# Performance work log

Measured on AMD Instinct MI355X. Metric: run time of the kernel, lower is better.

Reference implementation:

```python
import jax, jax.numpy as jnp
from jax import lax
import numpy as np

D_MODEL = 1024
BATCH = 8
SEQ = 2048
DEPTH = 4
DEC_BATCH = 128
DEC_SEQ = 8
PAST_LEN = 16384

N_MIXERS = 2
D_FF = 2816
EXPAND = 2
D_INNER = EXPAND * D_MODEL
SSD_HEAD_DIM = 64
SSD_HEADS = D_INNER // SSD_HEAD_DIM
SSD_GROUPS = 4
HEADS_PER_GROUP = SSD_HEADS // SSD_GROUPS
D_STATE = 128
CONV_W = 4
CONV_DIM = D_INNER + 2 * SSD_GROUPS * D_STATE
IN_DIM = D_INNER + CONV_DIM + SSD_HEADS
SSD_CHUNK = 128
POOL_WINDOWS = (2, 4, 8, 16)
POOL_GROUPS = len(POOL_WINDOWS)
POOL_GW = D_MODEL // POOL_GROUPS
POOL_BUF = max(POOL_WINDOWS) - 1
N_MEM = 256
MEM_HEADS = 4
MEM_HEAD_DIM = D_MODEL // MEM_HEADS
N_SSD_LAYERS = (DEPTH + 1) // 2
N_POOL_LAYERS = DEPTH // 2
EPS = 1e-5


def _rms(x, g):
    xf = x.astype(jnp.float32)
    r = lax.rsqrt(jnp.mean(xf * xf, axis=-1, keepdims=True) + EPS)
    return (xf * r * g.astype(jnp.float32)).astype(x.dtype)


def _swiglu(u, wg, wu, wd):
    return (jax.nn.silu(u @ wg) * (u @ wu)) @ wd


def _ssd_scan(x, dt, a, bm, cm, h0):
    Bsz, L = x.shape[0], x.shape[1]
    q = SSD_CHUNK if L % SSD_CHUNK == 0 else L
    nc = L // q
    x = x.reshape(Bsz, nc, q, SSD_GROUPS, HEADS_PER_GROUP, SSD_HEAD_DIM)
    dt = dt.reshape(Bsz, nc, q, SSD_GROUPS, HEADS_PER_GROUP)
    bm = bm.reshape(Bsz, nc, q, SSD_GROUPS, D_STATE)
    cm = cm.reshape(Bsz, nc, q, SSD_GROUPS, D_STATE)
    acs = jnp.cumsum(dt * a.reshape(SSD_GROUPS, HEADS_PER_GROUP), axis=2)
    xdt = x * dt[..., None]
    causal = jnp.tril(jnp.ones((q, q), dtype=bool))[:, :, None, None]
    seg = acs[:, :, :, None] - acs[:, :, None, :]
    decay = jnp.exp(jnp.where(causal, seg, -jnp.inf))
    cb = jnp.einsum('bcqgn,bckgn->bcqkg', cm, bm)
    y_diag = jnp.einsum('bcqkgh,bckghp->bcqghp', cb[..., None] * decay, xdt)
    decay_to_end = jnp.exp(acs[:, :, -1:] - acs)
    states = jnp.einsum('bcqgn,bcqgh,bcqghp->bcghpn', bm, decay_to_end, xdt)
    chunk_decay = jnp.exp(acs[:, :, -1])

    def step(h, inp):
        st, dec = inp
        return h * dec[..., None, None] + st, h

    h_init = h0.reshape(Bsz, SSD_GROUPS, HEADS_PER_GROUP, SSD_HEAD_DIM, D_STATE)
    h_final, h_prev = lax.scan(step, h_init, (jnp.moveaxis(states, 1, 0), jnp.moveaxis(chunk_decay, 1, 0)))
    h_prev = jnp.moveaxis(h_prev, 0, 1)
    y_off = jnp.einsum('bcqgn,bcghpn,bcqgh->bcqghp', cm, h_prev, jnp.exp(acs))
    y = (y_diag + y_off).reshape(Bsz, L, SSD_HEADS, SSD_HEAD_DIM)
    return y, h_final.reshape(Bsz, SSD_HEADS, SSD_HEAD_DIM, D_STATE)


def _ssd_mixer(u, conv_buf, ssm_state, in_w, conv_w, conv_b, dt_bias, a_log, d_skip, norm_w, out_w):
    Bsz, L, _ = u.shape
    zxbcdt = u @ in_w
    z = zxbcdt[..., :D_INNER]
    xbc = zxbcdt[..., D_INNER:D_INNER + CONV_DIM]
    dt_raw = zxbcdt[..., D_INNER + CONV_DIM:]
    xx = jnp.concatenate([conv_buf.astype(xbc.dtype), xbc], axis=1)
    conv = conv_b + sum(xx[:, k:k + L] * conv_w[k] for k in range(CONV_W))
    xbc = jax.nn.silu(conv)
    new_conv = xx[:, L:].astype(conv_buf.dtype)
    gn = SSD_GROUPS * D_STATE
    xs = xbc[..., :D_INNER].reshape(Bsz, L, SSD_HEADS, SSD_HEAD_DIM).astype(jnp.float32)
    bm = xbc[..., D_INNER:D_INNER + gn].reshape(Bsz, L, SSD_GROUPS, D_STATE).astype(jnp.float32)
    cm = xbc[..., D_INNER + gn:].reshape(Bsz, L, SSD_GROUPS, D_STATE).astype(jnp.float32)
    dt = jax.nn.softplus(dt_raw.astype(jnp.float32) + dt_bias.astype(jnp.float32))
    a = -jnp.exp(a_log.astype(jnp.float32))
    y, new_ssm = _ssd_scan(xs, dt, a, bm, cm, ssm_state.astype(jnp.float32))
    y = y + xs * d_skip.astype(jnp.float32)[:, None]
    y = y.reshape(Bsz, L, D_INNER) * jax.nn.silu(z.astype(jnp.float32))
    yg = y.reshape(Bsz, L, SSD_GROUPS, D_INNER // SSD_GROUPS)
    yg = yg * lax.rsqrt(jnp.mean(yg * yg, axis=-1, keepdims=True) + EPS)
    y = (yg.reshape(Bsz, L, D_INNER) * norm_w.astype(jnp.float32)).astype(u.dtype)
    return y @ out_w, new_conv, new_ssm.astype(ssm_state.dtype)


def _pool_mixer(u, buf, pos0, pool_w, pool_scale):
    Bsz, L, _ = u.shape
    xx = jnp.concatenate([buf.astype(jnp.float32), u.astype(jnp.float32)], axis=1)
    cs0 = jnp.concatenate([jnp.zeros((Bsz, 1, D_MODEL), jnp.float32), jnp.cumsum(xx, axis=1)], axis=1)
    end = cs0[:, POOL_BUF + 1:]
    pos = (pos0 + jnp.arange(L)).astype(jnp.float32)
    uf = u.astype(jnp.float32)
    outs = []
    for g, w in enumerate(POOL_WINDOWS):
        lo, hi = g * POOL_GW, (g + 1) * POOL_GW
        start = cs0[:, POOL_BUF + 1 - w:POOL_BUF + 1 - w + L, lo:hi]
        cnt = jnp.minimum(pos + 1.0, float(w))[None, :, None]
        mix = (end[..., lo:hi] - start) / cnt - uf[..., lo:hi]
        outs.append(jnp.einsum('bld,de->ble', mix, pool_w[g].astype(jnp.float32)))
    out = (jnp.concatenate(outs, axis=-1) * pool_scale.astype(jnp.float32)).astype(u.dtype)
    return out, xx[:, L:].astype(buf.dtype)


def _mem_kv(mem, g, wk, wv):
    Bsz = mem.shape[0]
    m = _rms(mem, g)
    k = (m @ wk).reshape(Bsz, N_MEM, MEM_HEADS, MEM_HEAD_DIM)
    v = (m @ wv).reshape(Bsz, N_MEM, MEM_HEADS, MEM_HEAD_DIM)
    return k, v


def _cross_attn(u, mk, mv, wq, wo):
    Bsz, L, _ = u.shape
    q = (u @ wq).reshape(Bsz, L, MEM_HEADS, MEM_HEAD_DIM)
    s = jnp.einsum('blhd,bmhd->bhlm', q.astype(jnp.float32), mk.astype(jnp.float32)) * (MEM_HEAD_DIM ** -0.5)
    p = jax.nn.softmax(s, axis=-1).astype(mv.dtype)
    o = jnp.einsum('bhlm,bmhd->blhd', p, mv).reshape(Bsz, L, D_MODEL)
    return o @ wo


def setup_inputs(seed: int = 0) -> dict:
    key = jax.random.key(seed)
    ks = iter(jax.random.split(key, 64))
    f32 = jnp.float32

    def nrm(shape, scale):
        return jax.random.normal(next(ks), shape, f32) * scale

    def gain(shape):
        return 1.0 + 0.05 * jax.random.normal(next(ks), shape, f32)

    dt0 = jnp.exp(jax.random.uniform(next(ks), (N_SSD_LAYERS, SSD_HEADS), f32)
                  * (np.log(0.1) - np.log(0.001)).astype(np.float32) + np.float32(np.log(0.001)))
    dt_bias = dt0 + jnp.log(-jnp.expm1(-dt0))
    a_log = jnp.log(jax.random.uniform(next(ks), (N_SSD_LAYERS, SSD_HEADS), f32, minval=1.0, maxval=16.0))
    return {
        "x_prompt": nrm((BATCH, SEQ, D_MODEL), 1.0),
        "x_sample": nrm((DEC_BATCH, DEC_SEQ, D_MODEL), 1.0),
        "mem_prompt": nrm((BATCH, N_MEM, D_MODEL), 1.0),
        "cache_mem_k": nrm((DEPTH, DEC_BATCH, N_MEM, MEM_HEADS, MEM_HEAD_DIM), 1.0),
        "cache_mem_v": nrm((DEPTH, DEC_BATCH, N_MEM, MEM_HEADS, MEM_HEAD_DIM), 1.0),
        "state_ssm": nrm((N_SSD_LAYERS, DEC_BATCH, SSD_HEADS, SSD_HEAD_DIM, D_STATE), 0.3),
        "state_conv": nrm((N_SSD_LAYERS, DEC_BATCH, CONV_W - 1, CONV_DIM), 1.0),
        "state_pool": nrm((N_POOL_LAYERS, DEC_BATCH, POOL_BUF, D_MODEL), 1.0),
        "norm_ffn1": gain((DEPTH, D_MODEL)),
        "ffn1_w_gate": nrm((DEPTH, D_MODEL, D_FF), D_MODEL ** -0.5),
        "ffn1_w_up": nrm((DEPTH, D_MODEL, D_FF), D_MODEL ** -0.5),
        "ffn1_w_down": nrm((DEPTH, D_FF, D_MODEL), D_FF ** -0.5),
        "norm_mix": gain((DEPTH, D_MODEL)),
        "ssd_in_w": nrm((N_SSD_LAYERS, D_MODEL, IN_DIM), D_MODEL ** -0.5),
        "ssd_conv_w": nrm((N_SSD_LAYERS, CONV_W, CONV_DIM), CONV_W ** -0.5),
        "ssd_conv_b": nrm((N_SSD_LAYERS, CONV_DIM), 0.02),
        "ssd_dt_bias": dt_bias,
        "ssd_a_log": a_log,
        "ssd_d": gain((N_SSD_LAYERS, SSD_HEADS)),
        "ssd_norm_w": gain((N_SSD_LAYERS, D_INNER)),
        "ssd_out_w": nrm((N_SSD_LAYERS, D_INNER, D_MODEL), D_INNER ** -0.5),
        "pool_w": nrm((N_POOL_LAYERS, POOL_GROUPS, POOL_GW, POOL_GW), POOL_GW ** -0.5),
        "pool_scale": gain((N_POOL_LAYERS, D_MODEL)),
        "norm_cross": gain((DEPTH, D_MODEL)),
        "norm_mem": gain((DEPTH, D_MODEL)),
        "xa_wq": nrm((DEPTH, D_MODEL, D_MODEL), D_MODEL ** -0.5),
        "xa_wk": nrm((DEPTH, D_MODEL, D_MODEL), D_MODEL ** -0.5),
        "xa_wv": nrm((DEPTH, D_MODEL, D_MODEL), D_MODEL ** -0.5),
        "xa_wo": nrm((DEPTH, D_MODEL, D_MODEL), D_MODEL ** -0.5),
        "norm_ffn2": gain((DEPTH, D_MODEL)),
        "ffn2_w_gate": nrm((DEPTH, D_MODEL, D_FF), D_MODEL ** -0.5),
        "ffn2_w_up": nrm((DEPTH, D_MODEL, D_FF), D_MODEL ** -0.5),
        "ffn2_w_down": nrm((DEPTH, D_FF, D_MODEL), D_FF ** -0.5),
        "final_norm": gain((D_MODEL,)),
    }


def reference(x_prompt, x_sample, mem_prompt, cache_mem_k, cache_mem_v, state_ssm, state_conv, state_pool,
              norm_ffn1, ffn1_w_gate, ffn1_w_up, ffn1_w_down, norm_mix,
              ssd_in_w, ssd_conv_w, ssd_conv_b, ssd_dt_bias, ssd_a_log, ssd_d, ssd_norm_w, ssd_out_w,
              pool_w, pool_scale, norm_cross, norm_mem, xa_wq, xa_wk, xa_wv, xa_wo,
              norm_ffn2, ffn2_w_gate, ffn2_w_up, ffn2_w_down, final_norm):

    def run_group(x, pos0, conv_in, ssm_in, pool_in, mem_k, mem_v):
        new_conv, new_ssm, new_pool = [], [], []
        for i in range(DEPTH):
            j = i // N_MIXERS
            x = x + 0.5 * _swiglu(_rms(x, norm_ffn1[i]), ffn1_w_gate[i], ffn1_w_up[i], ffn1_w_down[i])
            u = _rms(x, norm_mix[i])
            if i % N_MIXERS == 0:
                out, cs, ss = _ssd_mixer(u, conv_in[j], ssm_in[j], ssd_in_w[j], ssd_conv_w[j], ssd_conv_b[j],
                                         ssd_dt_bias[j], ssd_a_log[j], ssd_d[j], ssd_norm_w[j], ssd_out_w[j])
                new_conv.append(cs)
                new_ssm.append(ss)
            else:
                out, ps = _pool_mixer(u, pool_in[j], pos0, pool_w[j], pool_scale[j])
                new_pool.append(ps)
            x = x + out
            x = x + _cross_attn(_rms(x, norm_cross[i]), mem_k[i], mem_v[i], xa_wq[i], xa_wo[i])
            x = x + 0.5 * _swiglu(_rms(x, norm_ffn2[i]), ffn2_w_gate[i], ffn2_w_up[i], ffn2_w_down[i])
        return _rms(x, final_norm), jnp.stack(new_ssm), jnp.stack(new_conv), jnp.stack(new_pool)

    dt_p = x_prompt.dtype
    conv0 = [jnp.zeros((BATCH, CONV_W - 1, CONV_DIM), dt_p) for _ in range(N_SSD_LAYERS)]
    ssm0 = [jnp.zeros((BATCH, SSD_HEADS, SSD_HEAD_DIM, D_STATE), dt_p) for _ in range(N_SSD_LAYERS)]
    pool0 = [jnp.zeros((BATCH, POOL_BUF, D_MODEL), dt_p) for _ in range(N_POOL_LAYERS)]
    mk_p, mv_p = [], []
    for i in range(DEPTH):
        k_i, v_i = _mem_kv(mem_prompt, norm_mem[i], xa_wk[i], xa_wv[i])
        mk_p.append(k_i)
# ... rest of the reference not shown
```

## Files before the change

kernel.hip:

```cpp
#include <hip/hip_runtime.h>
#include <cstdio>
#include <cstdint>

#define GAS __attribute__((address_space(1)))
#define LAS __attribute__((address_space(3)))
typedef unsigned short bf16_t;
typedef short bf16x8 __attribute__((ext_vector_type(8)));
typedef float f32x4 __attribute__((ext_vector_type(4)));
typedef float f32x2 __attribute__((ext_vector_type(2)));
typedef unsigned u32x4 __attribute__((ext_vector_type(4)));
typedef unsigned u32x2 __attribute__((ext_vector_type(2)));

constexpr int D = 1024, FF = 2816, DI = 2048, CONVD = 3072, NHEAD = 32, HDIM = 64, NST = 128, NGRP = 4;
constexpr int INW = 5152, INP = 5376, ZXP = 5120;
constexpr int MP = 16384, MS = 1024, M = MP + MS;
constexpr int PB = 8, PL = 2048, SB = 128, SL = 8, NMEM = 256;
constexpr float EPS = 1e-5f;

__device__ __forceinline__ unsigned f2bf(float f) { unsigned u = __builtin_bit_cast(unsigned, f); return (u + 0x7fffu + ((u >> 16) & 1u)) >> 16; }
__device__ __forceinline__ float bf2f(unsigned h) { return __builtin_bit_cast(float, h << 16); }
__device__ __forceinline__ unsigned cvt_pk_bf16(float lo, float hi);
__device__ __forceinline__ unsigned pk2(float lo, float hi) { return cvt_pk_bf16(lo, hi); }
typedef __bf16 bf16x2_t __attribute__((ext_vector_type(2)));
__device__ __forceinline__ unsigned cvt_pk_bf16(float lo, float hi) { f32x2 v = {lo, hi}; bf16x2_t b = __builtin_convertvector(v, bf16x2_t); return __builtin_bit_cast(unsigned, b); }
__device__ __forceinline__ float fast_exp(float x) { return __builtin_amdgcn_exp2f(x * 1.4426950408889634f); }
__device__ __forceinline__ float silu_f(float x) { return x * __builtin_amdgcn_rcpf(1.0f + fast_exp(-x)); }
__device__ __forceinline__ float softplus_f(float x) { const float e = fast_exp(x); const float r = (x < -8.f) ? e : __builtin_amdgcn_logf(1.0f + e) * 0.6931471805599453f; return x > 20.f ? x : r; }
__device__ __forceinline__ int opaque(int x) { asm volatile("" : "+v"(x)); return x; }
__device__ __forceinline__ int lane_now() { int l; asm volatile("v_mbcnt_lo_u32_b32 %0, -1, 0\n\tv_mbcnt_hi_u32_b32 %0, -1, %0" : "=v"(l)); return l; }
__device__ __forceinline__ int tid_now(int wave) { return wave * 64 + lane_now(); }
__device__ __forceinline__ float shx(float v, int mask) { return __builtin_bit_cast(float, __builtin_amdgcn_ds_bpermute((lane_now() ^ mask) << 2, __builtin_bit_cast(int, v))); }
__device__ __forceinline__ float shi(float v, int src) { return __builtin_bit_cast(float, __builtin_amdgcn_ds_bpermute(src << 2, __builtin_bit_cast(int, v))); }
__device__ __forceinline__ float shup(float v, int o) { return __builtin_bit_cast(float, __builtin_amdgcn_ds_bpermute(((lane_now() - o) & 63) << 2, __builtin_bit_cast(int, v))); }
__device__ __forceinline__ float wave_sum(float v) {
#pragma unroll
    for (int o = 1; o < 64; o <<= 1) v += shx(v, o);
    return v;
}

namespace pg8 {
#define PG8_LAS __attribute__((address_space(3)))
constexpr int BM = 256, BK = 64, HALF = 128, HTB = HALF * BK * 2  , STAGE_BYTES = 8 * HTB, NXCD = 8, WGM = 8;

__host__ __device__ __forceinline__ int lds_byte(int r, int c) { const int st = (r >> 4) * 2 + (c >> 5), rr = r & 15, cc = c & 31, ob = rr * 64 + cc * 2; return st * 1024 + (ob ^ (((ob >> 9) & 1) << 5)); }
__host__ __device__ __forceinline__ void stage_rc(int b, int& R, int& C) { const int st = b / 1024, sb = b % 1024, swz = sb ^ (((sb >> 9) & 1) << 5); R = (st >> 1) * 16 + swz / 64; C = (st & 1) * 32 + (swz % 64) / 2; }
__host__ __device__ __forceinline__ int perm32(int rho) { const int n = rho >> 4, i = rho & 15; return 8 * (i >> 2) + 4 * n + (i & 3); }

struct Unit { int pm, pn; };
__host__ __device__ __forceinline__ int uni(int x) {
#if defined(__HIP_DEVICE_COMPILE__)
    x = __builtin_amdgcn_readfirstlane(x); asm volatile("" : "+s"(x)); return x;
#else
    return x;
#endif
}
struct Gemm { const bf16_t* A; const bf16_t* Bt; int K, lda, ldb, akoff; };

struct StaticOrder {
    int nM, nN, nwg, G, c;
    __host__ __device__ __forceinline__ void init(int M_, int N_, int G_, int c_) { nM = M_ / BM; nN = N_ / BM; nwg = nM * nN; G = G_; c = c_; }
    __host__ __device__ __forceinline__ bool next(int i, Unit& u) const {
        const long L = (long)i * G + c; if (L >= nwg) return false;
        int wgid = (int)L; { const int q = nwg / NXCD, r = nwg % NXCD, xcd = wgid % NXCD, off = wgid / NXCD; wgid = (xcd < r ? xcd * (q + 1) : r * (q + 1) + (xcd - r) * q) + off; }
        const int nig = WGM * nN, gid = wgid / nig, fm = gid * WGM, rem = wgid % nig;
        if (fm + WGM <= nM) { u.pm = uni(fm + rem % WGM); u.pn = uni(rem / WGM); }
        else { const int g2 = (nM % WGM) ? (nM % WGM) : 1; u.pm = uni(fm + rem % g2); u.pn = uni(rem / g2); }
        return true;
    }
};
struct KvOrder {
    int G, c;
    __host__ __device__ __forceinline__ bool next(int i, Unit& u) const {
        const int L = i * G + c; if (L >= 384) return false;
        const int l = L / 96, r = L % 96, b = r & 7, h = (r >> 3) & 3, ty = r >> 5;
        if (ty == 0) { u.pm = 32 + l * 8 + b; u.pn = l * 8 + h; } else if (ty == 1) { u.pm = 32 + l * 8 + b; u.pn = l * 8 + 4 + h; } else { u.pm = l * 8 + 4 + h; u.pn = 32 + l * 8 + b; }
        u.pm = uni(u.pm); u.pn = uni(u.pn);
        return true;
    }
};


struct EpiGU {
    static constexpr bool PERM = true;
    bf16_t* H;
    __device__ __forceinline__ void operator()(const f32x4 (&acc)[2][2][4][2], const Unit& u, int wr, int wc, int fr, int fq) const {
        const int row0 = u.pm * BM + wr * 64 + fr, col0 = u.pn * HALF + wc * 32 + 8 * fq;
#pragma unroll
        for (int ai = 0; ai < 2; ++ai)
#pragma unroll
            for (int m = 0; m < 4; ++m) {
                bf16_t* p = H + (unsigned)((row0 + ai * HALF + m * 16) * FF + col0);
                const f32x4 g0 = acc[ai][0][m][0], g1 = acc[ai][0][m][1], u0 = acc[ai][1][m][0], u1 = acc[ai][1][m][1];
                u32x4 w;
                w.x = cvt_pk_bf16(silu_f(g0[0]) * u0[0], silu_f(g0[1]) * u0[1]); w.y = cvt_pk_bf16(silu_f(g0[2]) * u0[2], silu_f(g0[3]) * u0[3]);
                w.z = cvt_pk_bf16(silu_f(g1[0]) * u1[0], silu_f(g1[1]) * u1[1]); w.w = cvt_pk_bf16(silu_f(g1[2]) * u1[2], silu_f(g1[3]) * u1[3]);
                *(u32x4*)p = w;
            }
    }
};
struct EpiRes {
    static constexpr bool PERM = false;
    const float* sp; const float* ss; float* X; float alpha; const float* scale;
    __device__ __forceinline__ void operator()(const f32x4 (&acc)[2][2][4][2], const Unit& u, int wr, int wc, int fr, int fq) const {
        const int row0 = u.pm * BM + wr * 64 + fr, col0 = u.pn * BM + wc * 32 + 4 * fq;
        const float* src = (u.pm < MP / BM) ? sp : (ss - (size_t)MP * D);
        f32x4 sc[2][2];
#pragma unroll
        for (int bj = 0; bj < 2; ++bj)
#pragma unroll
            for (int n = 0; n < 2; ++n) { sc[bj][n] = scale ? *(const f32x4*)(scale + col0 + bj * HALF + n * 16) : (f32x4){1.f, 1.f, 1.f, 1.f}; sc[bj][n] = sc[bj][n] * alpha; }
#pragma unroll
        for (int ai = 0; ai < 2; ++ai)
#pragma unroll
            for (int mp = 0; mp < 2; ++mp) {
                f32x4 v[2][2][2];
#pragma unroll
                for (int m2 = 0; m2 < 2; ++m2) { const unsigned off = (unsigned)((row0 + ai * HALF + (2 * mp + m2) * 16) * D + col0);
#pragma unroll
                    for (int bj = 0; bj < 2; ++bj)
#pragma unroll
                        for (int n = 0; n < 2; ++n) v[m2][bj][n] = *(const f32x4*)(src + (off + bj * HALF + n * 16)); }
#pragma unroll
                for (int m2 = 0; m2 < 2; ++m2) { const unsigned off = (unsigned)((row0 + ai * HALF + (2 * mp + m2) * 16) * D + col0);
#pragma unroll
                    for (int bj = 0; bj < 2; ++bj)
#pragma unroll
                        for (int n = 0; n < 2; ++n) *(f32x4*)(X + (off + bj * HALF + n * 16)) = v[m2][bj][n] + acc[ai][bj][2 * mp + m2][n] * sc[bj][n]; }
            }
    }
};
template <class T, class = void> struct epi_groups { static constexpr bool value = false; };
template <class T> struct epi_groups<T, decltype((void)T::GROUPS)> { static constexpr bool value = T::GROUPS; };
struct EpiResG : EpiRes {
    static constexpr bool GROUPS = true;
    const PG8_LAS float* tab;
    __device__ __forceinline__ void rescale_slab(f32x4 (&sa)[2], int gi, int fr) const { const float f = tab[(256 + fr) * 4 + gi]; sa[0] = sa[0] * f; sa[1] = sa[1] * f; }
    __device__ __forceinline__ void rescale(f32x4 (&acc)[2][2][4][2], int gi, int wr, int fr) const {
        const PG8_LAS float* t0 = tab + opaque((wr * 64 + fr) * 4 + gi);
#pragma unroll
        for (int ai = 0; ai < 2; ++ai)
#pragma unroll
            for (int m = 0; m < 4; ++m) {
                const float f = t0[(ai * HALF + m * 16) * 4];
#pragma unroll
                for (int bj = 0; bj < 2; ++bj)
#pragma unroll
                    for (int n = 0; n < 2; ++n) acc[ai][bj][m][n] = acc[ai][bj][m][n] * f;
            }
    }
};
struct EpiBf16 {
    static constexpr bool PERM = true;
    bf16_t* O; int ldc; int dt_tile; float* DT; const float* dt_bias;
    __device__ __forceinline__ void operator()(const f32x4 (&acc)[2][2][4][2], const Unit& u, int wr, int wc, int fr, int fq) const {
        const int row0 = u.pm * BM + wr * 64 + fr;
        if (u.pn == dt_tile) {
            if (wc == 0) {
#pragma unroll
                for (int n = 0; n < 2; ++n) { const f32x4 bv = *(const f32x4*)(dt_bias + 8 * fq + 4 * n);
#pragma unroll
                    for (int ai = 0; ai < 2; ++ai)
#pragma unroll
                        for (int m = 0; m < 4; ++m) { f32x4 v = acc[ai][0][m][n] + bv, o;
#pragma unroll
                            for (int i = 0; i < 4; ++i) o[i] = softplus_f(v[i]);
                            *(f32x4*)(DT + (unsigned)((row0 + ai * HALF + m * 16) * 32 + 8 * fq + 4 * n)) = o; } }
            }
            return;
        }
        const int col0 = u.pn * BM + wc * 32 + 8 * fq;
#pragma unroll
        for (int ai = 0; ai < 2; ++ai)
#pragma unroll
            for (int m = 0; m < 4; ++m) { bf16_t* rowp = O + (unsigned)((row0 + ai * HALF + m * 16) * ldc + col0);
#pragma unroll
                for (int bj = 0; bj < 2; ++bj) { const f32x4 v0 = acc[ai][bj][m][0], v1 = acc[ai][bj][m][1];
                    u32x4 w; w.x = cvt_pk_bf16(v0[0], v0[1]); w.y = cvt_pk_bf16(v0[2], v0[3]); w.z = cvt_pk_bf16(v1[0], v1[1]); w.w = cvt_pk_bf16(v1[2], v1[3]);
                    *(u32x4*)(rowp + bj * HALF) = w; } }
    }
};
struct EpiKV {
    static constexpr bool PERM = false;
    float* outK; float* outV; bf16_t* KB; bf16_t* VT;
    __device__ __forceinline__ void operator()(const f32x4 (&acc)[2][2][4][2], const Unit& u, int wr, int wc, int fr, int fq) const {
        const bool nat = u.pm >= 32;
        const int l = nat ? (u.pm - 32) >> 3 : u.pm >> 3, b = (nat ? u.pm - 32 : u.pn - 32) & 7, j = (nat ? u.pn : u.pm) & 7, h = j & 3;
        const bool wf = nat, wb = !(nat && j >= 4);
        const size_t boff = ((size_t)l * 2048 + b * 256) * D + h * 256;
        float* outp = (j >= 4 ? outV : outK) + boff;
        bf16_t* cp = nat ? KB + boff : VT + (size_t)((l * 8 + b) * 4 + h) * 65536;
        const int dl = wc * 32 + 4 * fq, rpitch = nat ? D : 256;
        int coff[2][2];
#pragma unroll
        for (int bj = 0; bj < 2; ++bj)
#pragma unroll
            for (int n = 0; n < 2; ++n) { const int kc = dl + bj * HALF + n * 16; coff[bj][n] = nat ? kc : ((kc & ~31) | (((kc >> 2) & 3) << 3) | (((kc >> 4) & 1) << 2)); }
#pragma unroll
        for (int ai = 0; ai < 2; ++ai)
#pragma unroll
            for (int m = 0; m < 4; ++m) {
                const int rowoff = (ai * HALF + wr * 64 + m * 16 + fr) * rpitch;
#pragma unroll
                for (int bj = 0; bj < 2; ++bj)
#pragma unroll
                    for (int n = 0; n < 2; ++n) {
                        const f32x4 v = acc[ai][bj][m][n];
                        const unsigned off = (unsigned)(rowoff + coff[bj][n]);
                        if (wf) *(f32x4*)(outp + off) = v;
                        if (wb) { u32x2 w; w.x = cvt_pk_bf16(v[0], v[1]); w.y = cvt_pk_bf16(v[2], v[3]); *(u32x2*)(cp + off) = w; }
                    }
            }
    }
};
constexpr int SLB_OFF = 131072 + 10240;
struct NoSlab { static constexpr bool ON = false; };
template <class E2> struct Slab { static constexpr bool ON = true; E2 e; };
template <class Epi, class Sched, bool ALIGN_EPI = false, bool SP2 = false, class SlabT = NoSlab>
__device__ __forceinline__ void gemm_phase(PG8_LAS unsigned char* lds, const Gemm g, const Sched& S, const Epi& E, int wave_, const SlabT& SL = SlabT{}) {
    static_assert(!SlabT::ON || SP2, "the slab rides in the SP2 schedule only");
    int tid_ = tid_now(wave_);
    const int tid = tid_, wid = __builtin_amdgcn_readfirstlane(tid >> 6), lane = tid & 63, wr = wid >> 2, wc = wid & 3, fr = lane & 15, fq = lane >> 4;
    const int K = g.K, nt = K / BK;
    unsigned voffA[2], voffB[2];
#pragma unroll
    for (int i = 0; i < 2; ++i) { int R, C; stage_rc(tid * 16 + i * 8192, R, C); const int Rb = Epi::PERM ? ((R & ~31) + perm32(R & 31)) : R;
        voffA[i] = (unsigned)(R * g.lda + C) * 2u; voffB[i] = (unsigned)(Rb * g.ldb + C) * 2u; }
    unsigned voffS = 0;
    if constexpr (SlabT::ON) { const int r = 2 * wid + (lane >> 5), p = lane & 31, c = (p >> 2) ^ (r & 7); voffS = (unsigned)(r * g.lda) * 2u + (unsigned)(c * 4 + (p & 3)) * 4u; }
    const int soff = (lane & 15) * 128, sq = lane >> 4, s7 = lane & 7;
    const size_t kstep = (size_t)(BK * 2);
    const size_t hstepA = (size_t)HALF * g.lda * 2, hstepB = (size_t)HALF * g.ldb * 2;
    const size_t tstepA = 2 * hstepA, tstepB = 2 * hstepB, akoffb = (size_t)g.akoff * 2;
    const unsigned ldsw = (unsigned)wid * 1024u;
    const int aoff = lds_byte(wr * 64 + fr, fq * 8), boff = lds_byte(wc * 32 + fr, fq * 8);
#define PG8_SA(b, h) (((b) * 2 + (h)) * HTB)
#define PG8_SB(b, h) ((4 + (b) * 2 + (h)) * HTB)
#define PG8_STAGE(bufoff, gbase, voff) do { _Pragma("unroll") for (int _i = 0; _i < 2; ++_i) \
        __builtin_amdgcn_global_load_lds((const unsigned*)((const char*)(gbase) + (voff)[_i]), (PG8_LAS unsigned*)(lds + (bufoff) + ldsw + _i * 8192), 16, 0, 0); } while (0)
#define PG8_LDA(dst, b, h) do { _Pragma("unroll") for (int m = 0; m < 4; ++m) _Pragma("unroll") for (int k = 0; k < 2; ++k) dst[m][k] = *(const PG8_LAS bf16x8*)(lds + PG8_SA(b, h) + aoff + m * 2048 + k * 1024); } while (0)
#define PG8_LDB(dst, b, h) do { _Pragma("unroll") for (int n = 0; n < 2; ++n) _Pragma("unroll") for (int k = 0; k < 2; ++k) dst[n][k] = *(const PG8_LAS bf16x8*)(lds + PG8_SB(b, h) + boff + n * 2048 + k * 1024); } while (0)
#define PG8_MMA(ai, bj, At, Bt) do { __builtin_amdgcn_s_setprio(1); _Pragma("unroll") for (int m = 0; m < 4; ++m) _Pragma("unroll") for (int n = 0; n < 2; ++n) _Pragma("unroll") for (int k = 0; k < 2; ++k) \
        acc[ai][bj][m][n] = __builtin_amdgcn_mfma_f32_16x16x32_bf16(Bt[n][k], At[m][k], acc[ai][bj][m][n], 0, 0, 0); __builtin_amdgcn_s_setprio(0); } while (0)
#define PG8_STAGE_S(b, gbase) do { if constexpr (SlabT::ON) __builtin_amdgcn_global_load_lds((const unsigned*)((const char*)(gbase) + voffS), (PG8_LAS unsigned*)(lds + SLB_OFF + (b) * 2048 + wid * 256), 4, 0, 0); } while (0)
#define PG8_LDS_S(b) do { if constexpr (SlabT::ON) { _Pragma("unroll") for (int k = 0; k < 2; ++k) SAf[k] = *(const PG8_LAS bf16x8*)(lds + SLB_OFF + (b) * 2048 + soff + (((4 * k + sq) ^ s7) << 4)); } } while (0)
#define PG8_MMA_S() do { if constexpr (SlabT::ON) { __builtin_amdgcn_s_setprio(1); if (wr == 0) { _Pragma("unroll") for (int n = 0; n < 2; ++n) _Pragma("unroll") for (int k = 0; k < 2; ++k) sacc[n] = __builtin_amdgcn_mfma_f32_16x16x32_bf16(B0[n][k], SAf[k], sacc[n], 0, 0, 0); } \
        else { _Pragma("unroll") for (int n = 0; n < 2; ++n) _Pragma("unroll") for (int k = 0; k < 2; ++k) sacc[n] = __builtin_amdgcn_mfma_f32_16x16x32_bf16(B1[n][k], SAf[k], sacc[n], 0, 0, 0); } __builtin_amdgcn_s_setprio(0); } } while (0)
#define PG8_WAIT_V8() do { if constexpr (SlabT::ON) asm volatile("s_waitcnt vmcnt(9)" ::: "memory"); else asm volatile("s_waitcnt vmcnt(8)" ::: "memory"); } while (0)
#define PG8_WAIT_V(n) asm volatile("s_waitcnt vmcnt(" #n ")" ::: "memory")
#define PG8_WAIT_L(n) asm volatile("s_waitcnt lgkmcnt(" #n ")" ::: "memory")
#define PG8_BAR __builtin_amdgcn_s_barrier()
#define PG8_SCHED __builtin_amdgcn_sched_barrier(0)
    Unit cur, nxt; int ui = 0;
    if (!S.next(0, cur)) return;
    f32x4 acc[2][2][4][2];
#pragma unroll
    for (int a = 0; a < 2; ++a)
#pragma unroll
        for (int b = 0; b < 2; ++b)
#pragma unroll
            for (int m = 0; m < 4; ++m)
#pragma unroll
                for (int n = 0; n < 2; ++n) acc[a][b][m][n] = (f32x4){0.f, 0.f, 0.f, 0.f};
    bf16x8 At[4][2], B0[2][2], B1[2][2];
    f32x4 sacc[2] = {{0.f, 0.f, 0.f, 0.f}, {0.f, 0.f, 0.f, 0.f}}; bf16x8 SAf[2];
    (void)sacc; (void)SAf; (void)soff; (void)sq; (void)s7; (void)voffS;
    const char* cA = (const char*)g.A + (size_t)cur.pm * tstepA + (size_t)cur.pn * akoffb; const char* cB = (const char*)g.Bt + (size_t)cur.pn * tstepB;
    const size_t sstep = (size_t)16 * g.lda * 2, sbase = (size_t)MP * g.lda * 2;
    const char* cS = (const char*)g.A + sbase + (size_t)cur.pm * sstep + (size_t)cur.pn * akoffb;
    if constexpr (SP2) {
        PG8_STAGE_S(0, cS);
        PG8_STAGE(PG8_SB(0, 0), cB, voffB); PG8_STAGE(PG8_SB(0, 1), cB + hstepB, voffB); PG8_STAGE(PG8_SA(0, 0), cA, voffA); PG8_STAGE(PG8_SA(0, 1), cA + hstepA, voffA);
        if (wr == 1) PG8_BAR;
        PG8_WAIT_V(2); PG8_BAR;
        PG8_STAGE_S(1, cS + kstep);
        PG8_STAGE(PG8_SB(1, 0), cB + kstep, voffB); PG8_STAGE(PG8_SA(1, 0), cA + kstep, voffA); PG8_STAGE(PG8_SB(1, 1), cB + hstepB + kstep, voffB);
        PG8_WAIT_V(6); PG8_BAR;
    } else {
        PG8_STAGE(PG8_SB(0, 0), cB, voffB); PG8_STAGE(PG8_SA(0, 0), cA, voffA); PG8_STAGE(PG8_SB(0, 1), cB + hstepB, voffB); PG8_STAGE(PG8_SA(0, 1), cA + hstepA, voffA);
        if (wr == 1) PG8_BAR;
        PG8_WAIT_V(4); PG8_BAR;
        PG8_STAGE(PG8_SB(1, 0), cB + kstep, voffB); PG8_STAGE(PG8_SA(1, 0), cA + kstep, voffA); PG8_STAGE(PG8_SB(1, 1), cB + hstepB + kstep, voffB);
        PG8_WAIT_V(6); PG8_BAR;
    }
    for (;;) {
        const bool has_next = S.next(ui + 1, nxt);
        const char* nA = has_next ? (const char*)g.A + (size_t)nxt.pm * tstepA + (size_t)nxt.pn * akoffb : cA; const char* nB = has_next ? (const char*)g.Bt + (size_t)nxt.pn * tstepB : cB;
        const char* nS = has_next ? (const char*)g.A + sbase + (size_t)nxt.pm * sstep + (size_t)nxt.pn * akoffb : cS;
        const int tspan = epi_groups<Epi>::value ? 8 : nt;
        for (int tg = 0; tg < nt; tg += tspan) {
        if constexpr (epi_groups<Epi>::value) { if (tg != 0) { const int lh = lane_now() & 15; E.rescale(acc, (tg >> 3) - 1, wr, lh); if constexpr (SlabT::ON) E.rescale_slab(sacc, (tg >> 3) - 1, lh); } }
        for (int t = tg; t < tg + tspan; t += 2) {
            const bool last = (t == nt - 2);
// ... 704 lines not shown
        LAS float* dst = qd < 16 ? xsS + t * 64 + 4 * qd : (qd < 48 ? bmS + t * 132 + 4 * (qd - 16) : cmS + t * 132 + 4 * (qd - 48));
        *(LAS f32x4*)dst = (f32x4){bf2f(raw.x & 0xffffu), bf2f(raw.x >> 16), bf2f(raw.y & 0xffffu), bf2f(raw.y >> 16)};
    }
    wave_lds_sync();
#pragma unroll
    for (int t = 0; t < 8; ++t) { const float xd = xsS[t * 64 + lane] * dtv[t]; xdtS[t * 64 + lane] = xd; xdtwS[t * 64 + lane] = xd * __expf(tot - acs[t]); }
    { const int t = lane >> 3, k = lane & 7; float s = 0.f;
#pragma unroll 8
      for (int n = 0; n < 128; n += 4) { const f32x4 c4 = *(const LAS f32x4*)(cmS + t * 132 + n), b4 = *(const LAS f32x4*)(bmS + k * 132 + n); s += (c4[0] * b4[0] + c4[1] * b4[1]) + (c4[2] * b4[2] + c4[3] * b4[3]); }
      LmS[lane] = (k <= t) ? s * __expf(acsS[t] - acsS[k]) : 0.f; }
    wave_lds_sync();
    bf16x8 cmF[4];
#pragma unroll
    for (int ks = 0; ks < 4; ++ks) cmF[ks] = pack8(*(const LAS f32x4*)(cmS + tq * 132 + 32 * ks + 8 * kq), *(const LAS f32x4*)(cmS + tq * 132 + 32 * ks + 8 * kq + 4));
    float Lrow[8];
#pragma unroll
    for (int k = 0; k < 8; ++k) Lrow[k] = LmS[tq * 8 + k];
    const float eacs = __expf(acsS[tq]);
    float ssacc = 0.f;
#pragma unroll
    for (int pt = 0; pt < 4; ++pt) {
        const int p = 16 * pt + pl;
        const int kqo = opaque(kq);
        float xw[8];
#pragma unroll
        for (int t = 0; t < 8; ++t) xw[t] = xdtwS[t * 64 + p];
        f32x4 yacc = {0.f, 0.f, 0.f, 0.f};
#pragma unroll
        for (int ks = 0; ks < 4; ++ks) {
            const f32x4 h0a = hc[pt][2 * ks], h0b = hc[pt][2 * ks + 1];
            yacc = __builtin_amdgcn_mfma_f32_16x16x32_bf16(pack8(h0a, h0b), cmF[ks], yacc, 0, 0, 0);
            f32x4 na = h0a * cdec, nb = h0b * cdec;
#pragma unroll
            for (int t = 0; t < 8; ++t) { na = na + *(const LAS f32x4*)(bmS + t * 132 + 32 * ks + 8 * kqo) * xw[t]; nb = nb + *(const LAS f32x4*)(bmS + t * 132 + 32 * ks + 8 * kqo + 4) * xw[t]; }
            *(f32x4*)(so + (unsigned)(p * NST + 32 * ks + 8 * kq)) = na; *(f32x4*)(so + (unsigned)(p * NST + 32 * ks + 8 * kq + 4)) = nb;
        }
#pragma unroll
        for (int r = 0; r < 4; ++r) {
            const int pp = 16 * pt + 4 * kq + r;
            float y = eacs * yacc[r] + dsk * xsS[tq * 64 + pp];
#pragma unroll
            for (int k = 0; k < 8; ++k) y += Lrow[k] * xdtS[k * 64 + pp];
            if (pl < 8) {
                const size_t grow = row0 + tq;
                const float z = bf2f(ZX[grow * ZXP + h * 64 + pp]);
                const float vv = y * silu_f(z);
                V[grow * DI + h * 64 + pp] = (bf16_t)f2bf(vv);
                ssacc += vv * vv;
            }
        }
        asm volatile("" ::: "memory");
    }
    ssacc += shx(ssacc, 16);
    ssacc += shx(ssacc, 32);
    if (lane < 8) SS[(row0 + lane) * 32 + h] = ssacc;
    wave_lds_sync();
}

__device__ __forceinline__ void scan_phase(const Frame& F, const Args& a, int jl) {
#ifndef REP_SP
#define REP_SP 1
#endif
#ifndef REP_SS
#define REP_SS 1
#endif
    for (int rep = 0; rep < REP_SP; ++rep)
    for (int u = blockIdx.x; u < PB * NHEAD; u += F.G) {
        const int x = u & 7, hi = (u >> 3) & 7, z = u >> 6, bg = x + 8 * z;
        scan_prompt_unit(F, a, jl, bg >> 2, (bg & 3) * 8 + hi);
    }
    for (int rep = 0; rep < REP_SS; ++rep)
    for (int u = F.gw; u < SB * NHEAD; u += F.ngw) scan_sample_unit(F, a, jl, u >> 5, u & 31);
    const bf16_t* ZX = (const bf16_t*)(F.ws + WS_ZX);
    for (int i = F.gw * 64 + F.lane; i < (PB + SB) * 3 * (CONVD / 4); i += F.ngw * 64) {
        const int c4 = i % (CONVD / 4), rr = (i / (CONVD / 4)) % 3, bb = i / (3 * (CONVD / 4));
        const size_t row = bb < PB ? (size_t)bb * PL + (PL - 3) + rr : (size_t)MP + (size_t)(bb - PB) * SL + (SL - 3) + rr;
        const u32x2 raw = *(const u32x2*)(ZX + row * ZXP + DI + c4 * 4);
        float* o = bb < PB ? F.out + OUT_CONV_P + (((size_t)jl * PB + bb) * 3 + rr) * CONVD + c4 * 4 : F.out + OUT_CONV_S + (((size_t)jl * SB + (bb - PB)) * 3 + rr) * CONVD + c4 * 4;
        *(f32x4*)o = (f32x4){bf2f(raw.x & 0xffffu), bf2f(raw.x >> 16), bf2f(raw.y & 0xffffu), bf2f(raw.y >> 16)};
    }
}

constexpr float ATT_C = 0.0625f * 1.4426950408889634f;
__device__ __forceinline__ void stage_256x256(LAS unsigned char* L, const bf16_t* src, int pitch, int tid) {
#pragma unroll 1
    for (int hseg = 0; hseg < 2; ++hseg) {
        u32x4 st[8];
#pragma unroll
        for (int i = 0; i < 8; ++i) { const int c = tid + NTHR * (i + 8 * hseg), row = c >> 5, ch = c & 31; st[i] = *(const u32x4*)(src + (unsigned)(row * pitch + ch * 8)); }
#pragma unroll
        for (int i = 0; i < 8; ++i) { const int c = tid + NTHR * (i + 8 * hseg), row = c >> 5, ch = c & 31; *(LAS u32x4*)(L + row * 512 + ((ch ^ (row & 15)) << 4)) = st[i]; }
    }
}
__device__ __forceinline__ void attn_prompt_wg(const Frame& F, const bf16_t* Qp, const bf16_t* Kp, const bf16_t* VTp, bf16_t* Op) {
    LAS unsigned char* L = F.lds;
    const int lane = opaque(F.lane), w = F.wave, tid = w * 64 + lane, fr = lane & 15, fq = lane >> 4;
    stage_256x256(L, Kp, D, tid);
    __syncthreads();
    bf16x8 pf[2][8];
#pragma unroll
    for (int qh = 0; qh < 2; ++qh) {
        const int qrow = qh * 128 + w * 16 + fr;
        bf16x8 qf[8];
#pragma unroll
        for (int ks = 0; ks < 8; ++ks) qf[ks] = *(const bf16x8*)(Qp + (unsigned)(qrow * D + ks * 32 + 8 * fq));
        f32x4 s[16];
#pragma unroll
        for (int kt = 0; kt < 16; ++kt) {
            f32x4 acc = {0.f, 0.f, 0.f, 0.f};
#pragma unroll
            for (int ks = 0; ks < 8; ++ks)
                acc = __builtin_amdgcn_mfma_f32_16x16x32_bf16(*(const LAS bf16x8*)(L + (kt * 16 + fr) * 512 + (((ks * 4 + fq) ^ fr) << 4)), qf[ks], acc, 0, 0, 0);
            s[kt] = acc;
            asm volatile("" ::: "memory");
        }
        float mx = -3.0e38f;
#pragma unroll
        for (int kt = 0; kt < 16; ++kt)
#pragma unroll
            for (int r = 0; r < 4; ++r) mx = fmaxf(mx, s[kt][r]);
        mx = fmaxf(mx, shx(mx, 16)); mx = fmaxf(mx, shx(mx, 32));
        float sum = 0.f;
#pragma unroll
        for (int kt = 0; kt < 16; ++kt)
#pragma unroll
            for (int r = 0; r < 4; ++r) { const float p = __builtin_amdgcn_exp2f((s[kt][r] - mx) * ATT_C); s[kt][r] = p; sum += p; }
        sum += shx(sum, 16); sum += shx(sum, 32);
        const float inv = 1.0f / sum;
#pragma unroll
        for (int k2 = 0; k2 < 8; ++k2) pf[qh][k2] = pack8(s[2 * k2] * inv, s[2 * k2 + 1] * inv);
        asm volatile("" ::: "memory");
    }
    __syncthreads();
    stage_256x256(L, VTp, 256, tid);
    __syncthreads();
    const int qrow0 = w * 16 + fr;
#pragma unroll 2
    for (int dt = 0; dt < 16; ++dt) {
        f32x4 o0 = {0.f, 0.f, 0.f, 0.f}, o1 = {0.f, 0.f, 0.f, 0.f};
#pragma unroll
        for (int k2 = 0; k2 < 8; ++k2) {
            const bf16x8 vf = *(const LAS bf16x8*)(L + (dt * 16 + fr) * 512 + (((k2 * 4 + fq) ^ fr) << 4));
            o0 = __builtin_amdgcn_mfma_f32_16x16x32_bf16(vf, pf[0][k2], o0, 0, 0, 0);
            o1 = __builtin_amdgcn_mfma_f32_16x16x32_bf16(vf, pf[1][k2], o1, 0, 0, 0);
        }
        u32x2 w0, w1; w0.x = cvt_pk_bf16(o0[0], o0[1]); w0.y = cvt_pk_bf16(o0[2], o0[3]); w1.x = cvt_pk_bf16(o1[0], o1[1]); w1.y = cvt_pk_bf16(o1[2], o1[3]);
        *(u32x2*)(Op + (unsigned)(qrow0 * D + dt * 16 + 4 * fq)) = w0;
        *(u32x2*)(Op + (unsigned)((qrow0 + 128) * D + dt * 16 + 4 * fq)) = w1;
        asm volatile("" ::: "memory");
    }
    __syncthreads();
}
constexpr int AS_STAT = MISC_OFF + 1024;
__device__ __forceinline__ void attn_sample_wg(const Frame& F, const bf16_t* Qp, const float* Kp, const float* Vp, bf16_t* Op) {
    LAS float* RED = (LAS float*)F.lds; LAS float* MXS = (LAS float*)(F.lds + AS_STAT); LAS float* SMS = MXS + 128;
    const int lane = F.lane, w = F.wave, fr = lane & 15, fq = lane >> 4;
    bf16x8 qf[8];
#pragma unroll
    for (int ks = 0; ks < 8; ++ks) qf[ks] = *(const bf16x8*)(Qp + (unsigned)((fr & 7) * D + ks * 32 + 8 * fq));
    f32x4 s[2];
#pragma unroll
    for (int x = 0; x < 2; ++x) {
        f32x4 acc = {0.f, 0.f, 0.f, 0.f};
        const float* kp = Kp + (unsigned)((w * 32 + x * 16 + fr) * D + 8 * fq);
#pragma unroll
        for (int ks = 0; ks < 8; ++ks) { const f32x4 k0 = *(const f32x4*)(kp + ks * 32), k1 = *(const f32x4*)(kp + ks * 32 + 4); acc = __builtin_amdgcn_mfma_f32_16x16x32_bf16(pack8(k0, k1), qf[ks], acc, 0, 0, 0); }
        s[x] = acc;
    }
#define AS_LOADV(dst_, db_) do { _Pragma("unroll") for (int j = 0; j < 8; ++j) { const int key = w * 32 + (j < 4 ? 4 * fq + j : 16 + 4 * fq + (j - 4)); dst_[j] = *(const f32x4*)(Vp + (unsigned)(key * D + (db_) * 64 + 4 * fr)); } } while (0)
#define AS_PROC(src_, db_) do { _Pragma("unroll") for (int i = 0; i < 4; ++i) { \
            u32x4 wv; wv.x = cvt_pk_bf16(src_[0][i], src_[1][i]); wv.y = cvt_pk_bf16(src_[2][i], src_[3][i]); wv.z = cvt_pk_bf16(src_[4][i], src_[5][i]); wv.w = cvt_pk_bf16(src_[6][i], src_[7][i]); \
            const f32x4 o = __builtin_amdgcn_mfma_f32_16x16x32_bf16(pf, __builtin_bit_cast(bf16x8, wv), (f32x4){0.f, 0.f, 0.f, 0.f}, 0, 0, 0); \
            *(LAS f32x4*)(RED + ((w * 16 + (db_) * 4 + i) * 64 + lane) * 4) = o; } } while (0)
    f32x4 va0[8], va1[8];
    AS_LOADV(va0, 0); AS_LOADV(va1, 1);
    float mx = fmaxf(fmaxf(fmaxf(s[0][0], s[0][1]), fmaxf(s[0][2], s[0][3])), fmaxf(fmaxf(s[1][0], s[1][1]), fmaxf(s[1][2], s[1][3])));
    mx = fmaxf(mx, shx(mx, 16)); mx = fmaxf(mx, shx(mx, 32));
    if (fq == 0) MXS[w * 16 + fr] = mx;
    lds_barrier();
    float gm = MXS[fr];
#pragma unroll
    for (int w2 = 1; w2 < 8; ++w2) gm = fmaxf(gm, MXS[w2 * 16 + fr]);
    float sum = 0.f;
#pragma unroll
    for (int x = 0; x < 2; ++x)
#pragma unroll
        for (int r = 0; r < 4; ++r) { const float p = __builtin_amdgcn_exp2f((s[x][r] - gm) * ATT_C); s[x][r] = p; sum += p; }
    sum += shx(sum, 16); sum += shx(sum, 32);
    if (fq == 0) SMS[w * 16 + fr] = sum;
    const bf16x8 pf = pack8(s[0], s[1]);
    {   f32x4 vb0[8], vb1[8];
        AS_LOADV(vb0, 2); AS_LOADV(vb1, 3);
        AS_PROC(va0, 0); AS_PROC(va1, 1); AS_PROC(vb0, 2); AS_PROC(vb1, 3);
    }
#undef AS_LOADV
#undef AS_PROC
    lds_barrier();
    {   const int db = w >> 1, i0 = 2 * (w & 1);
        f32x4 a0 = {0.f, 0.f, 0.f, 0.f}, a1 = {0.f, 0.f, 0.f, 0.f};
#pragma unroll
        for (int w2 = 0; w2 < 8; ++w2) { a0 = a0 + *(const LAS f32x4*)(RED + ((w2 * 16 + db * 4 + i0) * 64 + lane) * 4); a1 = a1 + *(const LAS f32x4*)(RED + ((w2 * 16 + db * 4 + i0 + 1) * 64 + lane) * 4); }
        if (fq < 2) {
#pragma unroll
            for (int r = 0; r < 4; ++r) {
                const int t = 4 * fq + r;
                float tot = 0.f;
#pragma unroll
                for (int w2 = 0; w2 < 8; ++w2) tot += SMS[w2 * 16 + t];
                const float inv = 1.0f / tot;
                *(unsigned*)(Op + (unsigned)(t * D + db * 64 + 4 * fr + i0)) = cvt_pk_bf16(a0[r] * inv, a1[r] * inv);
            }
        }
    }
    lds_barrier();
}
__device__ __forceinline__ void attn_phase(const Frame& F, const Args& a, int layer) {
    const bf16_t* Q = (const bf16_t*)(F.ws + WS_Q); bf16_t* O = (bf16_t*)(F.ws + WS_O);
    const bf16_t* KB = (const bf16_t*)(F.ws + WS_KB) + (size_t)layer * 2048 * D; const bf16_t* VT = (const bf16_t*)(F.ws + WS_VT) + (size_t)layer * 32 * 65536;
    const float* CK = a.in[I_CK] + (size_t)layer * SB * NMEM * D; const float* CV = a.in[I_CV] + (size_t)layer * SB * NMEM * D;
    for (int u = blockIdx.x; u < PB * 4 * (PL / 256); u += F.G) {
        const int x = u & 7, y = u >> 3, bh = x + 8 * (y >> 3), qb = y & 7, b = bh >> 2, h = bh & 3;
        const size_t row0 = (size_t)b * PL + qb * 256;
#ifndef NO_APW
        attn_prompt_wg(F, Q + row0 * D + h * 256, KB + (size_t)b * NMEM * D + h * 256, VT + (size_t)bh * 65536, O + row0 * D + h * 256);
#endif
    }
    Frame F2 = F; F2.tid = tid_now(F.wave); F2.lane = F2.tid & 63;
    for (int u = blockIdx.x; u < SB * 4; u += F.G) {
        const int b = u >> 2, h = u & 3; const size_t row0 = (size_t)MP + (size_t)b * SL;
#ifndef NO_ASW
        attn_sample_wg(F2, Q + row0 * D + h * 256, CK + (size_t)b * NMEM * D + h * 256, CV + (size_t)b * NMEM * D + h * 256, O + row0 * D + h * 256);
#endif
    }
}

constexpr int PH_PRO = 0, PH_KV = 1, PH_SEG0 = 2, PH_PER_SEG = 13, PH_FINAL = PH_SEG0 + 8 * PH_PER_SEG, PH_END = PH_FINAL + 1;
__global__ void __launch_bounds__(NTHR, 2) fwd(Args a) {
    extern __shared__ __attribute__((aligned(16))) unsigned char lds_raw[];
    Frame F;
    F.lds = (LAS unsigned char*)lds_raw;
    F.tid = threadIdx.x; F.lane = F.tid & 63; F.wave = __builtin_amdgcn_readfirstlane(F.tid >> 6);
    F.G = gridDim.x; F.gw = (int)blockIdx.x * NWAVES + F.wave; F.ngw = F.G * NWAVES;
    F.ws = a.ws; F.out = a.out;
    volatile LAS unsigned* MISC = (volatile LAS unsigned*)(F.lds + MISC_OFF);
    if (F.tid < 64) MISC[F.tid] = 0u;
    __syncthreads();
#if ONE_LAUNCH
    XcdBarrier bar = xcd_barrier_post((unsigned*)(a.ws + WS_CTL) + CW_BAR, MISC + 8, F.wave);
#define SEAM() xcd_barrier(bar)
#else
#define SEAM() do {} while (0)
#endif
#define PH(id) (a.ph_lo <= (id) && (id) < a.ph_hi)
#ifndef REP_SCAN
#define REP_SCAN 1
#endif
#ifndef REP_ATTN
#define REP_ATTN 1
#endif
#ifndef REP_NORM
#define REP_NORM 1
#endif
#ifndef REP_PRO
#define REP_PRO 1
#endif
#define REFRESH() do { F.tid = tid_now(F.wave); F.lane = F.tid & 63; F.ws = launder_u(a.ws); F.out = launder_f(a.out); F.gw = launder_i(F.gw); } while (0)
#define RELANE() do { F.tid = tid_now(F.wave); F.lane = F.tid & 63; } while (0)
#define WSB(off, T) ((T*)(F.ws + (off)))
#define XPTR WSB(WS_X, float)
#define SRC_P ((s == 0) ? a.in[I_XP] : (const float*)XPTR)
#define SRC_S ((s == 0) ? a.in[I_XS] : (const float*)XPTR + (size_t)MP * D)

#ifndef NO_PRO
    if (PH(PH_PRO)) for (int rep = 0; rep < REP_PRO; ++rep) { REFRESH(); p0_prologue(F, a); SEAM(); }
#endif
    const bool fill0 = (F.G == 256);
    if (PH(PH_KV)) {
        REFRESH();
        pg8::Gemm g{WSB(WS_WKV, const bf16_t), WSB(WS_WKV, const bf16_t), D, D, D, 0};
        pg8::KvOrder S{F.G, (int)blockIdx.x};
        pg8::EpiKV E{F.out + OUT_MK, F.out + OUT_MV, WSB(WS_KB, bf16_t), WSB(WS_VT, bf16_t)};
        pg8::gemm_phase<pg8::EpiKV, pg8::KvOrder, true, true>(F.lds, g, S, E, F.wave);
        if (fill0 && blockIdx.x >= 128) {
            RELANE(); Frame F2 = F; F2.gw = ((int)blockIdx.x - 128) * NWAVES + F.wave; F2.ngw = 128 * NWAVES;
            norm_phase<false>(F2, a.in[I_XP], a.in[I_XS], a.in[I_NF1], WSB(WS_U, bf16_t), WSB(WS_R, float), nullptr);
        }
        SEAM();
    }
#pragma unroll 1
    for (int s = 0; s < 8; ++s) {
        const int base = PH_SEG0 + s * PH_PER_SEG, layer = s >> 1, jl = layer >> 1;
        if (PH(base + 0) && !(fill0 && s == 0)) for (int rep = 0; rep < REP_NORM; ++rep) { REFRESH(); norm_phase<false>(F, SRC_P, SRC_S, a.in[(s & 1) ? I_NF2 : I_NF1] + layer * D, WSB(WS_U, bf16_t), WSB(WS_R, float), nullptr); SEAM(); }
#ifndef REP_GU
#define REP_GU 1
#endif
#ifndef REP_DOWN
#define REP_DOWN 1
#endif
        if (PH(base + 1)) for (int rep = 0; rep < REP_GU; ++rep) {
            REFRESH();
            pg8::Gemm g{WSB(WS_U, const bf16_t), WSB(WS_WGU + (size_t)s * SZ_WGU, const bf16_t), D, D, D, 0};
            pg8::StaticOrder S; S.init(M, 2 * FF, F.G, (int)blockIdx.x);
            pg8::EpiGU E{WSB(WS_H, bf16_t)};
            pg8::gemm_phase<pg8::EpiGU, pg8::StaticOrder, true, true>(F.lds, g, S, E, F.wave);
            SEAM();
        }
        if (PH(base + 2)) for (int rep = 0; rep < REP_DOWN; ++rep) {
// ... 129 lines not shown
```

Before: 4.853 ms.

## Drop transposed V GEMM; read natural V via LDS transpose loads in attention

The memory K/V projection no longer computes a separate transposed V tile set (384 to 256 work units). V is stored in natural row-major bf16 like K, and the prompt attention PV stage loads it into LDS unchanged and uses ds_read_b64_tr_b16 transpose reads to build MFMA operands. This removes a redundant GEMM pass and its scattered writes, in exchange for inline-asm LDS transpose reads with a full lgkmcnt wait per dt step and no unrolling. pk2 is also switched to a software rounding path.

```diff
diff --git a/kernel.hip b/kernel.hip
--- a/kernel.hip
+++ b/kernel.hip
@@ -19,8 +19,7 @@
 
 __device__ __forceinline__ unsigned f2bf(float f) { unsigned u = __builtin_bit_cast(unsigned, f); return (u + 0x7fffu + ((u >> 16) & 1u)) >> 16; }
 __device__ __forceinline__ float bf2f(unsigned h) { return __builtin_bit_cast(float, h << 16); }
-__device__ __forceinline__ unsigned cvt_pk_bf16(float lo, float hi);
-__device__ __forceinline__ unsigned pk2(float lo, float hi) { return cvt_pk_bf16(lo, hi); }
+__device__ __forceinline__ unsigned pk2(float lo, float hi) { return f2bf(lo) | (f2bf(hi) << 16); }
 typedef __bf16 bf16x2_t __attribute__((ext_vector_type(2)));
 __device__ __forceinline__ unsigned cvt_pk_bf16(float lo, float hi) { f32x2 v = {lo, hi}; bf16x2_t b = __builtin_convertvector(v, bf16x2_t); return __builtin_bit_cast(unsigned, b); }
 __device__ __forceinline__ float fast_exp(float x) { return __builtin_amdgcn_exp2f(x * 1.4426950408889634f); }
@@ -71,10 +70,9 @@
 struct KvOrder {
     int G, c;
     __host__ __device__ __forceinline__ bool next(int i, Unit& u) const {
-        const int L = i * G + c; if (L >= 384) return false;
-        const int l = L / 96, r = L % 96, b = r & 7, h = (r >> 3) & 3, ty = r >> 5;
-        if (ty == 0) { u.pm = 32 + l * 8 + b; u.pn = l * 8 + h; } else if (ty == 1) { u.pm = 32 + l * 8 + b; u.pn = l * 8 + 4 + h; } else { u.pm = l * 8 + 4 + h; u.pn = 32 + l * 8 + b; }
-        u.pm = uni(u.pm); u.pn = uni(u.pn);
+        const int L = i * G + c; if (L >= 256) return false;
+        const int l = L >> 6, r = L & 63, b = r & 7, j = r >> 3;
+        u.pm = uni(32 + l * 8 + b); u.pn = uni(l * 8 + j);
         return true;
     }
 };
@@ -181,33 +179,26 @@
 };
 struct EpiKV {
     static constexpr bool PERM = false;
-    float* outK; float* outV; bf16_t* KB; bf16_t* VT;
+    float* outK; float* outV; bf16_t* KB; bf16_t* VB;
     __device__ __forceinline__ void operator()(const f32x4 (&acc)[2][2][4][2], const Unit& u, int wr, int wc, int fr, int fq) const {
-        const bool nat = u.pm >= 32;
-        const int l = nat ? (u.pm - 32) >> 3 : u.pm >> 3, b = (nat ? u.pm - 32 : u.pn - 32) & 7, j = (nat ? u.pn : u.pm) & 7, h = j & 3;
-        const bool wf = nat, wb = !(nat && j >= 4);
+        const int l = (u.pm - 32) >> 3, b = (u.pm - 32) & 7, j = u.pn & 7, h = j & 3;
         const size_t boff = ((size_t)l * 2048 + b * 256) * D + h * 256;
         float* outp = (j >= 4 ? outV : outK) + boff;
-        bf16_t* cp = nat ? KB + boff : VT + (size_t)((l * 8 + b) * 4 + h) * 65536;
-        const int dl = wc * 32 + 4 * fq, rpitch = nat ? D : 256;
-        int coff[2][2];
-#pragma unroll
-        for (int bj = 0; bj < 2; ++bj)
-#pragma unroll
-            for (int n = 0; n < 2; ++n) { const int kc = dl + bj * HALF + n * 16; coff[bj][n] = nat ? kc : ((kc & ~31) | (((kc >> 2) & 3) << 3) | (((kc >> 4) & 1) << 2)); }
+        bf16_t* cp = (j >= 4 ? VB : KB) + boff;
+        const int dl = wc * 32 + 4 * fq;
 #pragma unroll
         for (int ai = 0; ai < 2; ++ai)
 #pragma unroll
             for (int m = 0; m < 4; ++m) {
-                const int rowoff = (ai * HALF + wr * 64 + m * 16 + fr) * rpitch;
+                const int rowoff = (ai * HALF + wr * 64 + m * 16 + fr) * D;
 #pragma unroll
                 for (int bj = 0; bj < 2; ++bj)
 #pragma unroll
                     for (int n = 0; n < 2; ++n) {
                         const f32x4 v = acc[ai][bj][m][n];
-                        const unsigned off = (unsigned)(rowoff + coff[bj][n]);
-                        if (wf) *(f32x4*)(outp + off) = v;
-                        if (wb) { u32x2 w; w.x = cvt_pk_bf16(v[0], v[1]); w.y = cvt_pk_bf16(v[2], v[3]); *(u32x2*)(cp + off) = w; }
+                        const unsigned off = (unsigned)(rowoff + dl + bj * HALF + n * 16);
+                        *(f32x4*)(outp + off) = v;
+                        u32x2 w; w.x = cvt_pk_bf16(v[0], v[1]); w.y = cvt_pk_bf16(v[2], v[3]); *(u32x2*)(cp + off) = w;
                     }
             }
     }
@@ -1078,6 +1069,16 @@
 }
 
 constexpr float ATT_C = 0.0625f * 1.4426950408889634f;
+__device__ __forceinline__ void stage_256x256_tr(LAS unsigned char* L, const bf16_t* src, int pitch, int tid) {
+#pragma unroll 1
+    for (int hseg = 0; hseg < 2; ++hseg) {
+        u32x4 st[8];
+#pragma unroll
+        for (int i = 0; i < 8; ++i) { const int c = tid + NTHR * (i + 8 * hseg), row = c >> 5, ch = c & 31; st[i] = *(const u32x4*)(src + (unsigned)(row * pitch + ch * 8)); }
+#pragma unroll
+        for (int i = 0; i < 8; ++i) { const int c = tid + NTHR * (i + 8 * hseg), row = c >> 5, ch = c & 31; *(LAS u32x4*)(L + row * 512 + ((ch ^ ((row & 3) << 1)) << 4)) = st[i]; }
+    }
+}
 __device__ __forceinline__ void stage_256x256(LAS unsigned char* L, const bf16_t* src, int pitch, int tid) {
 #pragma unroll 1
     for (int hseg = 0; hseg < 2; ++hseg) {
@@ -1128,22 +1129,29 @@
         asm volatile("" ::: "memory");
     }
     __syncthreads();
-    stage_256x256(L, VTp, 256, tid);
+    stage_256x256_tr(L, VTp, D, tid);
     __syncthreads();
     const int qrow0 = w * 16 + fr;
-#pragma unroll 2
+    const unsigned trq = (unsigned)((lane & 15) >> 2), trp = (unsigned)(lane & 3), trrow = (unsigned)(4 * fq) + trq;
+#pragma unroll 1
     for (int dt = 0; dt < 16; ++dt) {
+        const unsigned a0 = (unsigned)(size_t)L + trrow * 512u + (((2u * ((unsigned)dt ^ trq)) + (trp >> 1)) << 4) + 8u * (trp & 1u), a1 = a0 + 65536u;
+        u32x2 r0, r1, r2, r3, r4, r5, r6, r7, r8, r9, r10, r11, r12, r13, r14, r15;
+        asm volatile("ds_read_b64_tr_b16 %0, %16\n\tds_read_b64_tr_b16 %1, %16 offset:8192\n\tds_read_b64_tr_b16 %2, %16 offset:16384\n\tds_read_b64_tr_b16 %3, %16 offset:24576\n\t"
+                     "ds_read_b64_tr_b16 %4, %16 offset:32768\n\tds_read_b64_tr_b16 %5, %16 offset:40960\n\tds_read_b64_tr_b16 %6, %16 offset:49152\n\tds_read_b64_tr_b16 %7, %16 offset:57344\n\t"
+                     "ds_read_b64_tr_b16 %8, %17\n\tds_read_b64_tr_b16 %9, %17 offset:8192\n\tds_read_b64_tr_b16 %10, %17 offset:16384\n\tds_read_b64_tr_b16 %11, %17 offset:24576\n\t"
+                     "ds_read_b64_tr_b16 %12, %17 offset:32768\n\tds_read_b64_tr_b16 %13, %17 offset:40960\n\tds_read_b64_tr_b16 %14, %17 offset:49152\n\tds_read_b64_tr_b16 %15, %17 offset:57344\n\t"
+                     "s_waitcnt lgkmcnt(0)"
+                     : "=&v"(r0), "=&v"(r1), "=&v"(r2), "=&v"(r3), "=&v"(r4), "=&v"(r5), "=&v"(r6), "=&v"(r7), "=&v"(r8), "=&v"(r9), "=&v"(r10), "=&v"(r11), "=&v"(r12), "=&v"(r13), "=&v"(r14), "=&v"(r15)
+                     : "v"(a0), "v"(a1) : "memory");
         f32x4 o0 = {0.f, 0.f, 0.f, 0.f}, o1 = {0.f, 0.f, 0.f, 0.f};
-#pragma unroll
-        for (int k2 = 0; k2 < 8; ++k2) {
-            const bf16x8 vf = *(const LAS bf16x8*)(L + (dt * 16 + fr) * 512 + (((k2 * 4 + fq) ^ fr) << 4));
-            o0 = __builtin_amdgcn_mfma_f32_16x16x32_bf16(vf, pf[0][k2], o0, 0, 0, 0);
-            o1 = __builtin_amdgcn_mfma_f32_16x16x32_bf16(vf, pf[1][k2], o1, 0, 0, 0);
-        }
+#define TR_MMA(k2_, lo_, hi_) do { const u32x4 av = {lo_.x, lo_.y, hi_.x, hi_.y}; o0 = __builtin_amdgcn_mfma_f32_16x16x32_bf16(__builtin_bit_cast(bf16x8, av), pf[0][k2_], o0, 0, 0, 0); \
+            o1 = __builtin_amdgcn_mfma_f32_16x16x32_bf16(__builtin_bit_cast(bf16x8, av), pf[1][k2_], o1, 0, 0, 0); } while (0)
+        TR_MMA(0, r0, r1); TR_MMA(1, r2, r3); TR_MMA(2, r4, r5); TR_MMA(3, r6, r7); TR_MMA(4, r8, r9); TR_MMA(5, r10, r11); TR_MMA(6, r12, r13); TR_MMA(7, r14, r15);
+#undef TR_MMA
         u32x2 w0, w1; w0.x = cvt_pk_bf16(o0[0], o0[1]); w0.y = cvt_pk_bf16(o0[2], o0[3]); w1.x = cvt_pk_bf16(o1[0], o1[1]); w1.y = cvt_pk_bf16(o1[2], o1[3]);
         *(u32x2*)(Op + (unsigned)(qrow0 * D + dt * 16 + 4 * fq)) = w0;
         *(u32x2*)(Op + (unsigned)((qrow0 + 128) * D + dt * 16 + 4 * fq)) = w1;
-        asm volatile("" ::: "memory");
     }
     __syncthreads();
 }
@@ -1212,13 +1220,13 @@
 }
 __device__ __forceinline__ void attn_phase(const Frame& F, const Args& a, int layer) {
     const bf16_t* Q = (const bf16_t*)(F.ws + WS_Q); bf16_t* O = (bf16_t*)(F.ws + WS_O);
-    const bf16_t* KB = (const bf16_t*)(F.ws + WS_KB) + (size_t)layer * 2048 * D; const bf16_t* VT = (const bf16_t*)(F.ws + WS_VT) + (size_t)layer * 32 * 65536;
+    const bf16_t* KB = (const bf16_t*)(F.ws + WS_KB) + (size_t)layer * 2048 * D; const bf16_t* VB = (const bf16_t*)(F.ws + WS_VT) + (size_t)layer * 2048 * D;
     const float* CK = a.in[I_CK] + (size_t)layer * SB * NMEM * D; const float* CV = a.in[I_CV] + (size_t)layer * SB * NMEM * D;
     for (int u = blockIdx.x; u < PB * 4 * (PL / 256); u += F.G) {
         const int x = u & 7, y = u >> 3, bh = x + 8 * (y >> 3), qb = y & 7, b = bh >> 2, h = bh & 3;
         const size_t row0 = (size_t)b * PL + qb * 256;
 #ifndef NO_APW
-        attn_prompt_wg(F, Q + row0 * D + h * 256, KB + (size_t)b * NMEM * D + h * 256, VT + (size_t)bh * 65536, O + row0 * D + h * 256);
+        attn_prompt_wg(F, Q + row0 * D + h * 256, KB + (size_t)b * NMEM * D + h * 256, VB + (size_t)b * NMEM * D + h * 256, O + row0 * D + h * 256);
 #endif
     }
     Frame F2 = F; F2.tid = tid_now(F.wave); F2.lane = F2.tid & 63;
```

Result: no change. 4.824 ms (-0.6%).
